# Kernel optimization log

Measured on AMD Instinct MI355X. Metric: run time of the kernel, lower is better.

Reference implementation:

```python
import math
import jax
import jax.numpy as jnp
from jax import lax
import numpy as np

D_MODEL = 1024
BATCH = 8
SEQ = 4096
DEPTH = 4

GRID_W = 64
CTX_LEN = 256
HEAD_DIM = 64
ROPE_BASE = 10000.0
LN_EPS = 1e-5

A_HEADS = D_MODEL // 256
A_KV_HEADS = A_HEADS // 2
A_GROUP = A_HEADS // A_KV_HEADS
A_WIDTH = A_HEADS * HEAD_DIM
A_KV_WIDTH = A_KV_HEADS * HEAD_DIM
WINDOW = 128

B_HEADS = 3 * D_MODEL // 512
B_QK_DIM = 32
B_V_DIM = 2 * B_QK_DIM
B_QK_WIDTH = B_HEADS * 2 * B_QK_DIM
B_WIDTH = B_HEADS * B_V_DIM
Q_BLOCK = 128

C_HEADS = 3 * D_MODEL // 512
C_WIDTH = C_HEADS * HEAD_DIM
C_GATE_WIDTH = 2 * 2 * C_HEADS
CHUNK = 64

D_MIX = A_WIDTH + B_WIDTH + C_WIDTH
D_IN = 2 * A_WIDTH + 2 * A_KV_WIDTH + 2 * B_QK_WIDTH + 2 * B_WIDTH + 5 * C_WIDTH + C_GATE_WIDTH

ALPHA = (2 * DEPTH) ** 0.25
BETA = (8 * DEPTH) ** -0.25


def layer_norm(x, g, b):
    xf = x.astype(jnp.float32)
    mu = xf.mean(-1, keepdims=True)
    var = jnp.mean(jnp.square(xf - mu), -1, keepdims=True)
    y = (xf - mu) * lax.rsqrt(var + LN_EPS)
    return (y * g.astype(jnp.float32) + b.astype(jnp.float32)).astype(x.dtype)


def rms_norm(x, g):
    xf = x.astype(jnp.float32)
    y = xf * lax.rsqrt(jnp.mean(jnp.square(xf), -1, keepdims=True) + LN_EPS)
    return (y * g.astype(jnp.float32)).astype(x.dtype)


def axial_rope_tables(n_tokens, dim):
    rows = n_tokens // GRID_W
    row = jnp.broadcast_to(jnp.arange(rows, dtype=jnp.float32)[:, None], (rows, GRID_W)).reshape(-1)
    col = jnp.broadcast_to(jnp.arange(GRID_W, dtype=jnp.float32)[None, :], (rows, GRID_W)).reshape(-1)
    n_freq = dim // 4
    inv = ROPE_BASE ** (-jnp.arange(n_freq, dtype=jnp.float32) / n_freq)
    ar = row[:, None] * inv
    ac = col[:, None] * inv
    ang = jnp.concatenate([ar, ar, ac, ac], -1)
    return jnp.cos(ang), jnp.sin(ang)


def apply_rope(x, tables):
    cos, sin = tables
    shp = (cos.shape[0],) + (1,) * (x.ndim - 3) + (cos.shape[1],)
    cos = cos.reshape(shp)
    sin = sin.reshape(shp)
    x1, x2, x3, x4 = jnp.split(x, 4, axis=-1)
    rot = jnp.concatenate([-x2, x1, -x4, x3], -1)
    return (x * cos + rot * sin).astype(x.dtype)


def sink_softmax(s, sink):
    m = jnp.maximum(s.max(-1, keepdims=True), sink)
    p = jnp.exp(s - m)
    return p / (p.sum(-1, keepdims=True) + jnp.exp(sink - m))


def window_attention(q, k, v, qc, kc, vc, sink, with_ctx):
    B, T = q.shape[:2]
    nb = T // WINDOW
    scale = HEAD_DIM ** -0.5
    sink = sink.astype(jnp.float32).reshape(A_KV_HEADS, A_GROUP)[:, :, None, None]
    qb = q.reshape(B, nb, WINDOW, A_KV_HEADS, A_GROUP, HEAD_DIM)
    pad = ((0, 0), (WINDOW, WINDOW), (0, 0), (0, 0))
    kp = jnp.pad(k, pad).reshape(B, nb + 2, WINDOW, A_KV_HEADS, HEAD_DIM)
    vp = jnp.pad(v, pad).reshape(B, nb + 2, WINDOW, A_KV_HEADS, HEAD_DIM)
    kb = jnp.concatenate([kp[:, :-2], kp[:, 1:-1], kp[:, 2:]], axis=2)
    vb = jnp.concatenate([vp[:, :-2], vp[:, 1:-1], vp[:, 2:]], axis=2)
    s_loc = jnp.einsum('bnqgrd,bnkgd->bngrqk', qb, kb, preferred_element_type=jnp.float32) * scale
    r = jnp.arange(WINDOW)[:, None]
    j = jnp.arange(3 * WINDOW)[None, :]
    rel = j - WINDOW - r
    kpos = jnp.arange(nb)[:, None, None] * WINDOW - WINDOW + j[None]
    mask = (jnp.abs(rel) <= WINDOW)[None] & (kpos >= 0) & (kpos < T)
    s_loc = jnp.where(mask[None, :, None, None], s_loc, -jnp.inf)
    s_ctx = jnp.einsum('bnqgrd,bkgd->bngrqk', qb, kc, preferred_element_type=jnp.float32) * scale
    p = sink_softmax(jnp.concatenate([s_loc, s_ctx], -1), sink)
    n_loc = 3 * WINDOW
    o = (jnp.einsum('bngrqk,bnkgd->bnqgrd', p[..., :n_loc].astype(v.dtype), vb)
         + jnp.einsum('bngrqk,bkgd->bnqgrd', p[..., n_loc:].astype(v.dtype), vc))
    y = o.reshape(B, T, A_WIDTH)
    yc = None
    if with_ctx:
        Cn = qc.shape[1]
        qcb = qc.reshape(B, Cn, A_KV_HEADS, A_GROUP, HEAD_DIM)
        sc = jnp.einsum('bqgrd,bkgd->bgrqk', qcb, kc, preferred_element_type=jnp.float32) * scale
        pc = sink_softmax(sc, sink)
        yc = jnp.einsum('bgrqk,bkgd->bqgrd', pc.astype(vc.dtype), vc).reshape(B, Cn, A_WIDTH)
    return y, yc


def diff_attention(q, k, v, qc, kc, vc, lam, lam_init, norm_g, with_ctx):
    B, T = q.shape[:2]
    scale = B_QK_DIM ** -0.5

    def attend(qblk, keys, vals):
        s = jnp.einsum('bqhmd,bkhmd->bhmqk', qblk, keys, preferred_element_type=jnp.float32) * scale
        p = jax.nn.softmax(s, axis=-1)
        pd = p[:, :, 0] - lam * p[:, :, 1]
        return jnp.einsum('bhqk,bkhv->bqhv', pd.astype(vals.dtype), vals)

    k_all = jnp.concatenate([k, kc], axis=1)
    v_all = jnp.concatenate([v, vc], axis=1)
    nb = T // Q_BLOCK
    q_blocks = jnp.moveaxis(q.reshape(B, nb, Q_BLOCK, B_HEADS, 2, B_QK_DIM), 1, 0)
    o = lax.map(lambda qb: attend(qb, k_all, v_all), q_blocks)
    o = jnp.moveaxis(o, 0, 1).reshape(B, T, B_HEADS, B_V_DIM)
    y = (rms_norm(o, norm_g) * (1.0 - lam_init)).reshape(B, T, B_WIDTH)
    yc = None
    if with_ctx:
        oc = attend(qc, kc, vc)
        yc = (rms_norm(oc, norm_g) * (1.0 - lam_init)).reshape(B, qc.shape[1], B_WIDTH)
    return y, yc


def mlstm_scan(q, k, v, i_pre, logf, state):
    B, H, T, d = q.shape
    nc = T // CHUNK

    def to_chunks(a):
        return jnp.moveaxis(a.reshape(a.shape[:2] + (nc, CHUNK) + a.shape[3:]), 2, 0)

    xs = (to_chunks(q), to_chunks(k), to_chunks(v), to_chunks(i_pre), to_chunks(logf))
    lower = jnp.tril(jnp.ones((CHUNK, CHUNK), dtype=bool))

    def step(carry, inp):
        Cm, n, m = carry
        qc, kc, vc, ic, fc = inp
        b = jnp.cumsum(fc, axis=-1)
        log_d = jnp.where(lower, b[..., :, None] - b[..., None, :] + ic[..., None, :], -jnp.inf)
        m_inter = b + m[..., None]
        m_t = jnp.maximum(m_inter, log_d.max(-1))
        dmat = jnp.exp(log_d - m_t[..., None])
        s = jnp.einsum('bhtd,bhsd->bhts', qc, kc) * dmat
        w_inter = jnp.exp(m_inter - m_t)
        num = w_inter[..., None] * jnp.einsum('bhvd,bhtd->bhtv', Cm, qc) + jnp.einsum('bhts,bhsv->bhtv', s, vc)
        den = w_inter * jnp.einsum('bhd,bhtd->bht', n, qc) + s.sum(-1)
        h = num / jnp.maximum(jnp.abs(den), jnp.exp(-m_t))[..., None]
        b_last = b[..., -1]
        log_w = b_last[..., None] - b + ic
        m_new = jnp.maximum(b_last + m, log_w.max(-1))
        w = jnp.exp(log_w - m_new[..., None])
        decay = jnp.exp(b_last + m - m_new)
        C_new = decay[..., None, None] * Cm + jnp.einsum('bhs,bhsv,bhsd->bhvd', w, vc, kc)
        n_new = decay[..., None] * n + jnp.einsum('bhs,bhsd->bhd', w, kc)
        return (C_new, n_new, m_new), h

    state, hs = lax.scan(step, state, xs)
    return jnp.moveaxis(hs, 0, 2).reshape(B, H, T, d), state


def mlstm_branch(q, k, v, o, gates, qc, kc, vc, oc, gates_c, i_bias, f_bias, norm_g):
    def prep(q, k, v, gates):
        bht = lambda a: jnp.transpose(a, (0, 2, 1, 3)).astype(jnp.float32)
        g = jnp.transpose(gates.astype(jnp.float32), (2, 3, 0, 4, 1))
        return bht(q), bht(k) * HEAD_DIM ** -0.5, bht(v), g

    ql, kl, vl, gl = prep(q, k, v, gates)
    qx, kx, vx, gx = prep(qc, kc, vc, gates_c)
    B, H, _, d = ql.shape
    zero = (jnp.zeros((B, H, d, d), jnp.float32), jnp.zeros((B, H, d), jnp.float32), jnp.zeros((B, H), jnp.float32))
    flip = lambda a: jnp.flip(a, axis=2)
    h_lat_dirs = []
    h_ctx_dirs = []
    for direction in range(2):
        ib = i_bias[direction].astype(jnp.float32)[:, None]
        fb = f_bias[direction].astype(jnp.float32)[:, None]
        lat = (ql, kl, vl, gl[direction, 0] + ib, jax.nn.log_sigmoid(gl[direction, 1] + fb))
        cx = (qx, kx, vx, gx[direction, 0] + ib, jax.nn.log_sigmoid(gx[direction, 1] + fb))
        if direction == 1:
            lat = tuple(flip(a) for a in lat)
            cx = tuple(flip(a) for a in cx)
        hx, st = mlstm_scan(*cx, zero)
        hl, _ = mlstm_scan(*lat, st)
        if direction == 1:
            hx, hl = flip(hx), flip(hl)
        h_lat_dirs.append(hl)
        h_ctx_dirs.append(hx)
    g = norm_g.reshape(C_HEADS, HEAD_DIM)

    def finish(h, o_gate):
        h = rms_norm(jnp.transpose(h, (0, 2, 1, 3)), g)
        return (h.reshape(h.shape[0], h.shape[1], C_WIDTH) * jax.nn.sigmoid(o_gate.astype(jnp.float32))).astype(q.dtype)

    return (finish(h_lat_dirs[0] + h_lat_dirs[1], o), finish(h_ctx_dirs[0] + h_ctx_dirs[1], oc))


def split_proj(p):
    sizes = (A_WIDTH, A_KV_WIDTH, A_KV_WIDTH, A_WIDTH,
             B_QK_WIDTH, B_QK_WIDTH, B_WIDTH, B_WIDTH,
             C_WIDTH, C_WIDTH, C_WIDTH, C_WIDTH, C_WIDTH, C_GATE_WIDTH)
    return jnp.split(p, np.cumsum(sizes)[:-1].tolist(), axis=-1)


def heads(t, *shape):
    return t.reshape(t.shape[:2] + shape)


def hybrid_layer(x, ctx, c, c_ctx, w_mod, b_mod, w_in, sink, lam_vec, lam_init, diff_g,
                 i_bias, f_bias, mlstm_g, w_out, ln_g, ln_b, rope_a, rope_b, with_ctx):
    mod = jax.nn.silu(c) @ w_mod + b_mod
    mod_c = jax.nn.silu(c_ctx) @ w_mod + b_mod
    shift, scale, gate = jnp.split(mod, 3, axis=-1)
    shift_c, scale_c, gate_c = jnp.split(mod_c, 3, axis=-1)
    h = x * (1.0 + scale[:, None]) + shift[:, None]
    hc = ctx * (1.0 + scale_c) + shift_c
    qa, ka, va, za, qb, kb, vb, zb, qm, km, vm, om, zm, gm = split_proj(h @ w_in)
    qa_c, ka_c, va_c, za_c, qb_c, kb_c, vb_c, zb_c, qm_c, km_c, vm_c, om_c, zm_c, gm_c = split_proj(hc @ w_in)

    ya, ya_c = window_attention(
        apply_rope(heads(qa, A_HEADS, HEAD_DIM), rope_a), apply_rope(heads(ka, A_KV_HEADS, HEAD_DIM), rope_a),
        heads(va, A_KV_HEADS, HEAD_DIM),
        heads(qa_c, A_HEADS, HEAD_DIM), heads(ka_c, A_KV_HEADS, HEAD_DIM), heads(va_c, A_KV_HEADS, HEAD_DIM),
        sink, with_ctx)

    lv = lam_vec.astype(jnp.float32)
    lam = jnp.exp(jnp.sum(lv[0] * lv[1])) - jnp.exp(jnp.sum(lv[2] * lv[3])) + lam_init
    yb, yb_c = diff_attention(
        apply_rope(heads(qb, B_HEADS, 2, B_QK_DIM), rope_b), apply_rope(heads(kb, B_HEADS, 2, B_QK_DIM), rope_b),
        heads(vb, B_HEADS, B_V_DIM),
        heads(qb_c, B_HEADS, 2, B_QK_DIM), heads(kb_c, B_HEADS, 2, B_QK_DIM), heads(vb_c, B_HEADS, B_V_DIM),
        lam, lam_init, diff_g, with_ctx)

    ym, ym_c = mlstm_branch(
# ... rest of the reference not shown
```

## Files before the change

kernel.hip:

```cpp
#include <hip/hip_runtime.h>
#include <hip/hip_cooperative_groups.h>
#include <cstdio>
namespace cg = cooperative_groups;

#ifndef LAYER_LOOP_PRAGMA
#define LAYER_LOOP_PRAGMA _Pragma("nounroll")
#endif
#ifndef ONE_LAUNCH
#define ONE_LAUNCH 1
#endif

typedef unsigned short u16;
typedef __attribute__((ext_vector_type(8))) short bf16x8;
typedef __attribute__((ext_vector_type(4))) short s16x4;
typedef __attribute__((ext_vector_type(16))) float f32x16;
typedef __attribute__((ext_vector_type(2))) float f32x2;
typedef __attribute__((ext_vector_type(2))) __bf16 bf2_t;
#define DI __device__ __forceinline__
#define MFMA(a, b, c) __builtin_amdgcn_mfma_f32_32x32x16_bf16((a), (b), (c), 0, 0, 0)

constexpr int DM = 1024, NBATCH = 8, SEQ = 4096, CTXL = 256, DEPTH = 4;
constexpr int NLAT = NBATCH * SEQ;
constexpr int NCTX = NBATCH * CTXL;
constexpr int NTOK = NLAT + NCTX;
constexpr int DIN = 4248, NPAD = 4352;
constexpr int PC = 3392;
constexpr int LDK = 1024;
constexpr int KVS = 4416;
constexpr int KVL = SEQ + CTXL;
constexpr int P_QA = 0, P_KA = 256, P_ZA = 384, P_QB = 640, P_KB = 1024, P_ZB = 1408, P_QM = 1792, P_KM = 2176, P_OM = 2560, P_ZM = 2944;
constexpr float LN_EPS = 1e-5f;
constexpr float ALPHA = 1.6817928305074290f;
constexpr float LOG2E = 1.4426950408889634f;

constexpr size_t SZ_WI = 4ull * NPAD * LDK * 2, SZ_WO = 4ull * 1024 * LDK * 2, SZ_MOD = 4ull * 9 * 3072 * 4;
constexpr size_t OFF_WI = 0;
constexpr size_t OFF_WO = OFF_WI + SZ_WI;
constexpr size_t OFF_MOD = OFF_WO + SZ_WO;
constexpr size_t OFF_TABA = OFF_MOD + SZ_MOD;
constexpr size_t OFF_TABB = OFF_TABA + 8192;
constexpr size_t OFF_LAM = OFF_TABB + 4096;
constexpr size_t OFF_CTR = OFF_LAM + 256;
constexpr size_t OFF_HY = OFF_CTR + 256;
constexpr size_t OFF_P = OFF_HY + (size_t)NTOK * LDK * 2;
constexpr size_t OFF_G = OFF_P + (size_t)NTOK * PC * 2;
constexpr size_t OFF_VAT = OFF_G + (size_t)NTOK * 24 * 4;
constexpr size_t OFF_VBT = OFF_VAT + (size_t)NBATCH * 2 * 64 * KVS * 2;
constexpr size_t OFF_KMT = OFF_VBT + (size_t)NBATCH * 6 * 64 * KVS * 2;
constexpr size_t OFF_VMT = OFF_KMT + (size_t)NBATCH * 6 * 64 * KVS * 2;
constexpr size_t OFF_HD = OFF_VMT + (size_t)NBATCH * 6 * 64 * KVS * 2;
constexpr size_t OFF_XC = OFF_HD + 2ull * NTOK * 384 * 2;
constexpr size_t OFF_BAR = OFF_XC + (size_t)NCTX * 1024 * 4;
constexpr size_t BAR_BYTES = 16384;
constexpr int BAR_FINRDY_W = 3500;
constexpr int BAR_MIXCTR_W = 3700;
constexpr size_t WS_END = OFF_BAR + BAR_BYTES;

struct Params {
    const float *x, *c, *ctx, *c_ctx, *w_mod, *b_mod, *w_in, *sink, *dlam, *dng, *ib, *fb, *mng, *w_out, *ln_g, *ln_b;
    float* out;
    char* ws;
};

constexpr int SMEM_BYTES = 75776;
constexpr int DYN_LDS = 2 * SMEM_BYTES + 64;

DI unsigned pk2(float a, float b) { f32x2 v = {a, b}; bf2_t r = __builtin_convertvector(v, bf2_t); return __builtin_bit_cast(unsigned, r); }
DI u16 f2bf(float a) { return (u16)(pk2(a, 0.f) & 0xffffu); }
DI float bf2f(u16 v) { return __uint_as_float(((unsigned)v) << 16); }
DI float bflo(unsigned v) { return __uint_as_float(v << 16); }
DI float bfhi(unsigned v) { return __uint_as_float(v & 0xffff0000u); }
DI int crow(int e, int h) { return (e & 3) + 8 * (e >> 2) + 4 * h; }
DI float silu_f(float v) { return v / (1.f + __expf(-v)); }
DI float sigmoid_f(float v) { return 1.f / (1.f + __expf(-v)); }
DI bf16x8 pack8(const f32x16& x, int s) {
    uint4 u;
    u.x = pk2(x[8 * s + 0], x[8 * s + 1]); u.y = pk2(x[8 * s + 2], x[8 * s + 3]);
    u.z = pk2(x[8 * s + 4], x[8 * s + 5]); u.w = pk2(x[8 * s + 6], x[8 * s + 7]);
    return __builtin_bit_cast(bf16x8, u);
}
DI bf16x8 ld8(const u16* p) { return __builtin_bit_cast(bf16x8, *(const uint4*)p); }
DI bf16x8 ld4x2(const u16* p0, const u16* p1) { uint2 a = *(const uint2*)p0, b = *(const uint2*)p1; uint4 u = {a.x, a.y, b.x, b.y}; return __builtin_bit_cast(bf16x8, u); }
DI int lane_id() { int l; asm volatile("v_mbcnt_lo_u32_b32 %0, -1, 0\n\tv_mbcnt_hi_u32_b32 %0, -1, %0" : "=v"(l)); return l; }
struct VBC;
DI int opaque_tid(const VBC& vc);
typedef __attribute__((address_space(3))) unsigned lds_u32;
struct VBC { lds_u32* cnt; unsigned gen; int* mail; int wid; };
DI int opaque_tid(const VBC& vc) { int t = ((vc.wid & 3) << 6) | lane_id(); asm volatile("" : "+v"(t)); return t; }
#define VBID ((int)(blockIdx.x * 2 + (vc.wid >> 2)))
#define VGRID ((int)(gridDim.x * 2))
DI void vb_sync(VBC& vc) {
    vc.gen += 4u;
    __builtin_amdgcn_fence(__ATOMIC_RELEASE, "workgroup");
    asm volatile("s_waitcnt lgkmcnt(0)" ::: "memory");
    if (lane_id() == 0) __hip_atomic_fetch_add(vc.cnt, 1u, __ATOMIC_RELAXED, __HIP_MEMORY_SCOPE_WORKGROUP);
    while (__hip_atomic_load(vc.cnt, __ATOMIC_RELAXED, __HIP_MEMORY_SCOPE_WORKGROUP) < vc.gen) __builtin_amdgcn_s_sleep(1);
    __builtin_amdgcn_fence(__ATOMIC_ACQUIRE, "workgroup");
}
#define VSYNC() vb_sync(vc)
DI float wave_sum(float v) { for (int o = 32; o > 0; o >>= 1) v += __shfl_xor(v, o); return v; }
DI float wave_max(float v) { for (int o = 32; o > 0; o >>= 1) v = fmaxf(v, __shfl_xor(v, o)); return v; }

DI int wi_src(int n, float& sc) {
    sc = 1.f;
    if (n >= DIN) return -1;
    if (n < 384) {
        int p = n & 63, base = n & ~63, d;
        if (p < 32) d = (p >> 1) + 16 * (p & 1); else { int q = p - 32; d = 32 + (q >> 1) + 16 * (q & 1); }
        if (n < 256) sc = 0.125f * LOG2E;
        return base + d;
    }
    if (n >= 768 && n < 1536) {
        int p = n & 31, base = n & ~31, d;
        if (p < 16) d = (p >> 1) + 8 * (p & 1); else { int q = p - 16; d = 16 + (q >> 1) + 8 * (q & 1); }
        if (n < 1152) sc = 0.17677669529663687f * LOG2E;
        return base + d;
    }
    if (n >= 2688 && n < 3072) sc = 0.125f;
    return n;
}

DI void sincos_d(double a, float& c, float& s) {
    const double TWO_PI = 6.283185307179586476925;
    double k = rint(a / TWO_PI);
    double r = a - k * TWO_PI;
    double r2 = r * r, ts = r, tc = 1.0, ss = r, cc = 1.0;
    for (int i = 1; i <= 13; ++i) {
        tc *= -r2 / (double)((2 * i - 1) * (2 * i)); cc += tc;
        ts *= -r2 / (double)((2 * i) * (2 * i + 1)); ss += ts;
    }
    c = (float)cc; s = (float)ss;
}

DI void phase_pro1(const Params& p, char* smem, VBC& vc) {
    const int tid = opaque_tid(vc);
    u16* WI = (u16*)(p.ws + OFF_WI);
    u16* WO = (u16*)(p.ws + OFF_WO);
    float* MOD = (float*)(p.ws + OFF_MOD);
    const long total_wi = 4L * 128 * NPAD, total_wo = 4L * 128 * 1024;
    for (long idx = (long)VBID * 256 + tid; idx < total_wi + total_wo; idx += (long)VGRID * 256) {
        if (idx < total_wi) {
            int n = (int)(idx % NPAD); long t = idx / NPAD; int kg = (int)(t % 128), l = (int)(t / 128);
            float sc; int src = wi_src(n, sc);
            uint4 o = {0u, 0u, 0u, 0u};
            if (src >= 0) {
                const float* w = p.w_in + ((size_t)l * 1024 + kg * 8) * DIN + src;
                float v[8];
#pragma unroll
                for (int i = 0; i < 8; ++i) v[i] = w[(size_t)i * DIN] * sc;
                o.x = pk2(v[0], v[1]); o.y = pk2(v[2], v[3]); o.z = pk2(v[4], v[5]); o.w = pk2(v[6], v[7]);
            }
            *(uint4*)(WI + ((size_t)l * NPAD + n) * LDK + kg * 8) = o;
        } else {
            long j = idx - total_wi;
            int n = (int)(j % 1024); long t = j / 1024; int kg = (int)(t % 128), l = (int)(t / 128);
            const float* w = p.w_out + ((size_t)l * 1024 + kg * 8) * 1024 + n;
            float v[8];
#pragma unroll
            for (int i = 0; i < 8; ++i) v[i] = w[(size_t)i * 1024];
            uint4 o; o.x = pk2(v[0], v[1]); o.y = pk2(v[2], v[3]); o.z = pk2(v[4], v[5]); o.w = pk2(v[6], v[7]);
            *(uint4*)(WO + ((size_t)l * 1024 + n) * LDK + kg * 8) = o;
        }
    }
    float* ssc = (float*)smem;
    float* red = ssc + 9 * 1024;
    bool have = false;
    for (int item = VBID; item < 384; item += VGRID) {
        if (!have) {
            for (int i = tid; i < 9216; i += 256) { int r = i >> 10, k = i & 1023; float v = r < 8 ? p.c[r * 1024 + k] : p.c_ctx[k]; ssc[i] = silu_f(v); }
            VSYNC(); have = true;
        }
        const int l = item / 96, n0 = (item % 96) * 32, nl = tid & 31, ks = tid >> 5;
        const float* w = p.w_mod + ((size_t)l * 1024 + ks * 128) * 3072 + n0 + nl;
        float acc[9];
#pragma unroll
        for (int r = 0; r < 9; ++r) acc[r] = 0.f;
#pragma unroll 8
        for (int k = 0; k < 128; ++k) {
            float wv = w[(size_t)k * 3072];
#pragma unroll
            for (int r = 0; r < 9; ++r) acc[r] += ssc[r * 1024 + ks * 128 + k] * wv;
        }
#pragma unroll
        for (int r = 0; r < 9; ++r) red[(ks * 9 + r) * 32 + nl] = acc[r];
        VSYNC();
        for (int o = tid; o < 288; o += 256) {
            int r = o >> 5, nn = o & 31; float s = p.b_mod[l * 3072 + n0 + nn];
            for (int k2 = 0; k2 < 8; ++k2) s += red[(k2 * 9 + r) * 32 + nn];
            MOD[((size_t)l * 9 + r) * 3072 + n0 + nn] = s;
        }
        VSYNC();
    }
    if (VBID == VGRID - 1) {
        float2* TA = (float2*)(p.ws + OFF_TABA); float2* TB = (float2*)(p.ws + OFF_TABB);
        for (int i = tid; i < 1536; i += 256) {
            int pos, j, nf; if (i < 1024) { pos = i >> 4; j = i & 15; nf = 16; } else { int q = i - 1024; pos = q >> 3; j = q & 7; nf = 8; }
            float inv = (float)exp(-(double)j / (double)nf * 9.210340371976184);
            float ang = (float)pos * inv;
            float c, s; sincos_d((double)ang, c, s);
            if (i < 1024) TA[i] = make_float2(c, s); else TB[i - 1024] = make_float2(c, s);
        }
        if (tid < 4) {
            const float* lv = p.dlam + tid * 128; float s0 = 0.f, s1 = 0.f;
            for (int i = 0; i < 32; ++i) { s0 += lv[i] * lv[32 + i]; s1 += lv[64 + i] * lv[96 + i]; }
            float li = (float)(0.8 - 0.6 * exp(-0.3 * (double)tid));
            float* L = (float*)(p.ws + OFF_LAM); L[tid * 2] = expf(s0) - expf(s1) + li; L[tid * 2 + 1] = li;
        }
        if (tid < 64) ((int*)(p.ws + OFF_CTR))[tid] = 0;
    }
}

DI void phase_pro2(const Params& p, const VBC& vc) {
    u16* H = (u16*)(p.ws + OFF_HY);
    const float* MOD = (const float*)(p.ws + OFF_MOD);
    const int tid = opaque_tid(vc);
    for (long idx = (long)VBID * 256 + tid; idx < (long)NTOK * 128; idx += (long)VGRID * 256) {
        int row = (int)(idx >> 7), kg = (int)(idx & 127);
        const float* src = row < NLAT ? p.x + (size_t)row * 1024 : p.ctx + (size_t)(row - NLAT) * 1024;
        int r = row < NLAT ? (row >> 12) : 8;
        const float* md = MOD + (size_t)r * 3072 + kg * 8;
        float4 a0 = *(const float4*)(src + kg * 8), a1 = *(const float4*)(src + kg * 8 + 4);
        float4 sh0 = *(const float4*)(md), sh1 = *(const float4*)(md + 4), sc0 = *(const float4*)(md + 1024), sc1 = *(const float4*)(md + 1028);
        uint4 o;
        o.x = pk2(a0.x * (1.f + sc0.x) + sh0.x, a0.y * (1.f + sc0.y) + sh0.y);
        o.y = pk2(a0.z * (1.f + sc0.z) + sh0.z, a0.w * (1.f + sc0.w) + sh0.w);
        o.z = pk2(a1.x * (1.f + sc1.x) + sh1.x, a1.y * (1.f + sc1.y) + sh1.y);
        o.w = pk2(a1.z * (1.f + sc1.z) + sh1.z, a1.w * (1.f + sc1.w) + sh1.w);
        *(uint4*)(H + (size_t)row * LDK + kg * 8) = o;
    }
}

namespace pg8 {
#define PG8_LAS __attribute__((address_space(3)))
typedef unsigned short bf16_t;
typedef float f32x4 __attribute__((ext_vector_type(4)));
constexpr int BM = 256, BK = 64, HALF = 128, HTB = HALF * BK * 2  , STAGE_BYTES = 8 * HTB, NXCD = 8, WGM = 8;
DI int lds_byte(int r, int c) { const int st = (r >> 4) * 2 + (c >> 5), rr = r & 15, cc = c & 31, ob = rr * 64 + cc * 2; return st * 1024 + (ob ^ (((ob >> 9) & 1) << 5)); }
DI void stage_rc(int b, int& R, int& C) { const int st = b / 1024, sb = b % 1024, swz = sb ^ (((sb >> 9) & 1) << 5); R = (st >> 1) * 16 + swz / 64; C = (st & 1) * 32 + (swz % 64) / 2; }
DI int perm32(int rho) { const int n = rho >> 4, i = rho & 15; return 8 * (i >> 2) + 4 * n + (i & 3); }
struct Unit { int pm, pn; };
struct Gemm { const bf16_t* A; const bf16_t* Bt; int M, N, K; };
struct StaticOrder {
    int nM, nN, nwg, G, c;
    DI void init(int M, int N, int G_, int c_) { nM = M / BM; nN = N / BM; nwg = nM * nN; G = G_; c = c_; }
// ... 539 lines not shown
            n_reg = decay * n_reg + nacc;
            s_b[lane] = bb; s_a[lane] = aa; s_mt[lane] = mt; s_wi[lane] = wi; s_nq[lane] = nq; s_n[lane] = n_reg;
            if (lane == 0) s_sc[0] = decay;
            m_state = m_new;
        }
        VSYNC();
        {
            const int t = tt * 32 + r;
            const float bt = s_b[t], mtt = s_mt[t], wit = s_wi[t];
            bf16x8 qfr[4];
#pragma unroll
            for (int ks = 0; ks < 4; ++ks) qfr[ks] = ld8(sQ + t * AST + ks * 16 + h * 8);
            bf16x8 pf[2][2];
            float dsum = 0.f;
            {
                f32x16 sx[2];
#pragma unroll
                for (int si = 0; si < 2; ++si)
#pragma unroll
                    for (int e = 0; e < 16; ++e) sx[si][e] = 0.f;
#pragma unroll
                for (int ks = 0; ks < 4; ++ks)
#pragma unroll
                    for (int si = 0; si < 2; ++si) sx[si] = MFMA(ld8(sK + (si * 32 + r) * AST + ks * 16 + h * 8), qfr[ks], sx[si]);
#pragma unroll
                for (int si = 0; si < 2; ++si) {
#pragma unroll
                    for (int e = 0; e < 16; ++e) {
                        const int sidx = si * 32 + crow(e, h);
                        const bool valid = dir ? (sidx >= t) : (sidx <= t);
                        const float dm = valid ? __expf(bt + s_a[sidx] - mtt) : 0.f;
                        const float pv = sx[si][e] * dm; sx[si][e] = pv; dsum += pv;
                    }
                    pf[si][0] = pack8(sx[si], 0); pf[si][1] = pack8(sx[si], 1);
                }
            }
            dsum += __shfl_xor(dsum, 32);
            f32x16 Z;
#pragma unroll
            for (int e = 0; e < 16; ++e) Z[e] = 0.f;
#pragma unroll
            for (int dt = 0; dt < 2; ++dt)
#pragma unroll
                for (int sp = 0; sp < 2; ++sp) {
                    const u16* qp = sQ + t * AST + dt * 32 + sp * 16 + 4 * h;
                    Z = MFMA(pack8(Cst[dt], sp), ld4x2(qp, qp + 8), Z);
                }
#pragma unroll
            for (int e = 0; e < 16; ++e) Z[e] *= wit;
#pragma unroll
            for (int kk = 0; kk < 4; ++kk) {
                const int si = kk >> 1, sp = kk & 1;
                Z = MFMA(ld8(sVT + (vh * 32 + r) * AST + si * 32 + sp * 16 + 8 * h), pf[si][sp], Z);
            }
            const float den = wit * s_nq[t] + dsum;
            const float inv = 1.f / fmaxf(fabsf(den), __expf(-mtt));
            u16* hp = HD + (size_t)(prow0 + t) * 384 + hd * 64 + vh * 32 + 4 * h;
#pragma unroll
            for (int g = 0; g < 4; ++g) st_bf4(hp + 8 * g, Z[4 * g] * inv, Z[4 * g + 1] * inv, Z[4 * g + 2] * inv, Z[4 * g + 3] * inv);
            const float decay = s_sc[0];
            bf16x8 wv[4];
#pragma unroll
            for (int ks = 0; ks < 4; ++ks) {
                uint4 vv = *(const uint4*)(sVT + (vh * 32 + r) * AST + ks * 16 + h * 8);
                float4 w0 = *(const float4*)(s_w + ks * 16 + 4 * h), w1 = *(const float4*)(s_w + ks * 16 + 8 + 4 * h);
                uint4 u;
                u.x = pk2(bflo(vv.x) * w0.x, bfhi(vv.x) * w0.y); u.y = pk2(bflo(vv.y) * w0.z, bfhi(vv.y) * w0.w);
                u.z = pk2(bflo(vv.z) * w1.x, bfhi(vv.z) * w1.y); u.w = pk2(bflo(vv.w) * w1.z, bfhi(vv.w) * w1.w);
                wv[ks] = __builtin_bit_cast(bf16x8, u);
            }
#pragma unroll
            for (int dt = 0; dt < 2; ++dt)
#pragma unroll
                for (int e = 0; e < 16; ++e) Cst[dt][e] *= decay;
#pragma unroll
            for (int ks = 0; ks < 4; ++ks)
#pragma unroll
                for (int dt = 0; dt < 2; ++dt) Cst[dt] = MFMA(ld8(sKT + (dt * 32 + r) * AST + ks * 16 + h * 8), wv[ks], Cst[dt]);
        }
        VSYNC();
    }
}

DI void fin_item(const Params& p, int layer, int b, int hd, int quarter, bool with_ctx, int tid) {
    const u16* P = (const u16*)(p.ws + OFF_P);
    const u16* HF = (const u16*)(p.ws + OFF_HD); const u16* HB = HF + (size_t)NTOK * 384;
    u16* Y = (u16*)(p.ws + OFF_HY);
    const float* gn = p.mng + layer * 384;
    const int nlat = 1024, nctx = with_ctx ? 64 : 0;
    for (int i = tid; i < (nlat + nctx) * 16; i += 256) {
        const int tl = i >> 4, q = i & 15, col = hd * 64 + q * 4;
        const int tok = tl < nlat ? b * SEQ + quarter * 1024 + tl : NLAT + b * CTXL + quarter * 64 + (tl - nlat);
        uint2 a = *(const uint2*)(HF + (size_t)tok * 384 + col), bq = *(const uint2*)(HB + (size_t)tok * 384 + col);
        float s0 = bflo(a.x) + bflo(bq.x), s1 = bfhi(a.x) + bfhi(bq.x), s2 = bflo(a.y) + bflo(bq.y), s3 = bfhi(a.y) + bfhi(bq.y);
        float ss = s0 * s0 + s1 * s1 + s2 * s2 + s3 * s3;
        ss += __shfl_xor(ss, 1); ss += __shfl_xor(ss, 2); ss += __shfl_xor(ss, 4); ss += __shfl_xor(ss, 8);
        const float rs = rsqrtf(ss * (1.f / 64.f) + LN_EPS);
        float4 gv = *(const float4*)(gn + col);
        uint2 o = *(const uint2*)(P + (size_t)tok * PC + P_OM + col), z = *(const uint2*)(P + (size_t)tok * PC + P_ZM + col);
        st_bf4(Y + (size_t)tok * LDK + 640 + col,
               s0 * rs * gv.x * sigmoid_f(bflo(o.x)) * silu_f(bflo(z.x)), s1 * rs * gv.y * sigmoid_f(bfhi(o.x)) * silu_f(bfhi(z.x)),
               s2 * rs * gv.z * sigmoid_f(bflo(o.y)) * silu_f(bflo(z.y)), s3 * rs * gv.w * sigmoid_f(bfhi(o.y)) * silu_f(bfhi(z.y)));
    }
}
DI int next_item(int* ctr, int* s_item, VBC& vc) {
    if ((vc.wid & 3) == 0 && lane_id() == 0) *s_item = atomicAdd(ctr, 1);
    VSYNC();
    int item = *s_item;
    VSYNC();
    return item;
}
DI void phase_mix(const Params& p, int layer, char* smem, VBC& vc) {
    int* const s_item_p = vc.mail;
    const int xcd = blockIdx.x & 7;
    int* ctr = (int*)(p.ws + OFF_BAR) + BAR_MIXCTR_W + layer * 24 + xcd;
    unsigned* fin_ready = (unsigned*)(p.ws + OFF_BAR) + BAR_FINRDY_W + layer * 48;
    const bool with_ctx = layer < DEPTH - 1;
    if ((vc.wid >> 2) == 0 && blockIdx.x < 96) { __builtin_amdgcn_s_setprio(3); mlstm_chain(p, layer, smem, vc, blockIdx.x); __builtin_amdgcn_s_setprio(0);
        asm volatile("s_waitcnt vmcnt(0)" ::: "memory");
        VSYNC();
        if ((vc.wid & 3) == 0 && lane_id() == 0) {
            __builtin_amdgcn_fence(__ATOMIC_RELEASE, "agent");
            asm volatile("s_waitcnt vmcnt(0)" ::: "memory");
            __hip_atomic_fetch_add(fin_ready + (blockIdx.x >> 1), 1u, __ATOMIC_RELAXED, __HIP_MEMORY_SCOPE_AGENT);
        }
    }
    const int nB = 6 * 32, nBc = with_ctx ? 6 * 2 : 0;
    while (true) {
        int item = next_item(ctr, s_item_p, vc);
        if (item >= nB + nBc) break;
        int k, qb;
        if (item < nB) { k = item >> 5; qb = item & 31; } else { item -= nB; k = item >> 1; qb = 32 + (item & 1); }
        const int pb = xcd + 8 * k;
        attn_item<2>(p, layer, smem, vc, pb / 6, pb % 6, qb);
    }
    const int nA = 2 * 64, nAc = with_ctx ? 2 * 4 : 0;
    while (true) {
        int item = next_item(ctr + 8, s_item_p, vc);
        if (item >= nA + nAc) break;
        int k, hl, qb;
        if (item < nA) { k = item >> 6; hl = (item >> 5) & 1; qb = item & 31; } else { item -= nA; k = item >> 2; hl = (item >> 1) & 1; qb = 32 + (item & 1); }
        const int pk = xcd + 8 * k;
        attn_item<1>(p, layer, smem, vc, pk >> 1, 2 * (pk & 1) + hl, qb);
    }
    {
        const int tid = opaque_tid(vc);
        while (true) {
            const int item = next_item(ctr + 16, s_item_p, vc);
            if (item >= 24) break;
            const int pb = xcd + 8 * (item >> 2);
            if (tid == 0) {
                unsigned spins = 0;
                while (__hip_atomic_load(fin_ready + pb, __ATOMIC_RELAXED, __HIP_MEMORY_SCOPE_AGENT) < 2u && ++spins < (1u << 22)) __builtin_amdgcn_s_sleep(8);
                __builtin_amdgcn_fence(__ATOMIC_ACQUIRE, "agent");
                asm volatile("s_waitcnt vmcnt(0)" ::: "memory");
            }
            VSYNC();
            fin_item(p, layer, pb / 6, pb % 6, item & 3, with_ctx, tid);
        }
    }
}

DI void phase_ln(const Params& p, int layer, const VBC& vc) {
    const int nrows = layer < DEPTH - 1 ? NTOK : NLAT;
    const float* MOD = (const float*)(p.ws + OFF_MOD);
    u16* H = (u16*)(p.ws + OFF_HY);
    const float* g = p.ln_g + layer * 1024; const float* bta = p.ln_b + layer * 1024;
    const int tid = opaque_tid(vc);
    const int lane = tid & 63, gw = VBID * 4 + (tid >> 6), nw = VGRID * 4;
    for (int row = gw; row < nrows; row += nw) {
        float* xr = row < NLAT ? p.out + (size_t)row * 1024 : (float*)(p.ws + OFF_XC) + (size_t)(row - NLAT) * 1024;
        float4 v[4];
        float s = 0.f;
#pragma unroll
        for (int j = 0; j < 4; ++j) { v[j] = *(const float4*)(xr + lane * 4 + 256 * j); s += v[j].x + v[j].y + v[j].z + v[j].w; }
        const float mean = wave_sum(s) * (1.f / 1024.f);
        float q = 0.f;
#pragma unroll
        for (int j = 0; j < 4; ++j) { v[j].x -= mean; v[j].y -= mean; v[j].z -= mean; v[j].w -= mean; q += v[j].x * v[j].x + v[j].y * v[j].y + v[j].z * v[j].z + v[j].w * v[j].w; }
        const float rstd = rsqrtf(wave_sum(q) * (1.f / 1024.f) + LN_EPS);
        const int r = row < NLAT ? (row >> 12) : 8;
        const float* md = MOD + ((size_t)(layer + 1) * 9 + r) * 3072;
#pragma unroll
        for (int j = 0; j < 4; ++j) {
            const int n = lane * 4 + 256 * j;
            float4 gv = *(const float4*)(g + n), bv = *(const float4*)(bta + n), o;
            o.x = v[j].x * rstd * gv.x + bv.x; o.y = v[j].y * rstd * gv.y + bv.y; o.z = v[j].z * rstd * gv.z + bv.z; o.w = v[j].w * rstd * gv.w + bv.w;
            *(float4*)(xr + n) = o;
            if (layer < DEPTH - 1) {
                float4 sh = *(const float4*)(md + n), sc = *(const float4*)(md + 1024 + n);
                st_bf4(H + (size_t)row * LDK + n, o.x * (1.f + sc.x) + sh.x, o.y * (1.f + sc.y) + sh.y, o.z * (1.f + sc.z) + sh.z, o.w * (1.f + sc.w) + sh.w);
            }
        }
    }
}

constexpr int NPHASE = 2 + 5 * DEPTH;
#define XB_TMO      128
#define XB_XCNT(j)  (256  + 64 * (j))
#define XB_XSUB(j)  (1280 + 64 * (j))
#define XB_XGEN(j)  (2304 + 64 * (j))
#define XB_TOP      3328
#define XB_TOPGEN   3392
#define XB_SPIN_CAP (1u << 18)
DI unsigned xb_ld(unsigned* q)              { return __hip_atomic_load(q, __ATOMIC_RELAXED, __HIP_MEMORY_SCOPE_AGENT); }
DI unsigned xb_add(unsigned* q, unsigned v) { return __hip_atomic_fetch_add(q, v, __ATOMIC_RELAXED, __HIP_MEMORY_SCOPE_AGENT); }
DI unsigned xb_xcc_id() { return (unsigned)__builtin_amdgcn_s_getreg((3 << 11) | 20) & 0xFu; }
#define XB_SPIN(cond, bar) do { unsigned _sp = 0; while (cond) { __builtin_amdgcn_s_sleep(1); \
    if ((++_sp & 255u) == 0u) { if (xb_ld(&(bar)[XB_TMO])) break; if (_sp > XB_SPIN_CAP) { atomicAdd(&(bar)[XB_TMO], 1u); break; } } } } while (0)
struct XcdBarrier { unsigned* bar; unsigned x; volatile lds_u32* st; };
DI XcdBarrier xcd_barrier_post(unsigned* bar, volatile lds_u32* st, int wid) {
    XcdBarrier b; b.bar = bar; b.x = xb_xcc_id(); b.st = st;
    if (wid == 0 && lane_id() == 0) (void)xb_add(&bar[XB_XCNT(b.x)], 1u);
    return b;
}
DI void xcd_barrier_complete(unsigned* bar, unsigned x, unsigned& nloc, unsigned& nx) {
    const unsigned G = gridDim.x;
    unsigned sum, cnt, mine, sp = 0u;
    for (;;) {
        sum = 0u; cnt = 0u; mine = 0u;
#pragma unroll
        for (unsigned j = 0; j < 16; ++j) { const unsigned c = xb_ld(&bar[XB_XCNT(j)]); sum += c; cnt += (c > 0u) ? 1u : 0u; mine = (j == x) ? c : mine; }
        if (sum == G) break;
        __builtin_amdgcn_s_sleep(1);
        if ((++sp & 255u) == 0u) { if (xb_ld(&bar[XB_TMO])) break; if (sp > XB_SPIN_CAP) { atomicAdd(&bar[XB_TMO], 1u); break; } }
    }
    nloc = mine > 0u ? mine : 1u; nx = cnt > 0u ? cnt : 1u;
}
DI void xcd_barrier(const XcdBarrier& b, int wid) {
    asm volatile("s_waitcnt vmcnt(0)" ::: "memory");
    __syncthreads();
    if (wid == 0 && lane_id() == 0) {
        unsigned* bar = b.bar;
        __builtin_amdgcn_s_waitcnt(0);
        unsigned nloc = b.st[0], nx = b.st[1];
        if (nloc == 0u) { xcd_barrier_complete(bar, b.x, nloc, nx); b.st[0] = nloc; b.st[1] = nx; }
        const unsigned old = xb_add(&bar[XB_XSUB(b.x)], 1u);
        const unsigned gen = old / nloc;
        if (old + 1u == (gen + 1u) * nloc) {
            __builtin_amdgcn_fence(__ATOMIC_RELEASE, "agent");
            asm volatile("s_waitcnt vmcnt(0)" ::: "memory");
            const unsigned og = xb_add(&bar[XB_TOP], 1u);
            const unsigned tg = og / nx;
            if (og + 1u == (tg + 1u) * nx) xb_add(&bar[XB_TOPGEN], 1u);
            else XB_SPIN(xb_ld(&bar[XB_TOPGEN]) == tg, bar);
            __builtin_amdgcn_fence(__ATOMIC_ACQUIRE, "agent");
            xb_add(&bar[XB_XGEN(b.x)], 1u);
            asm volatile("s_waitcnt vmcnt(0)" ::: "memory");
        } else {
            XB_SPIN(xb_ld(&bar[XB_XGEN(b.x)]) == gen, bar);
            __builtin_amdgcn_fence(__ATOMIC_ACQUIRE, "agent");
            asm volatile("s_waitcnt vmcnt(0)" ::: "memory");
        }
    }
    __syncthreads();
}

__global__ void __launch_bounds__(512, 2) hybrid_fwd(Params p, int lo, int hi) {
    extern __shared__ __attribute__((aligned(16))) unsigned char dyn_lds[];
    const int wid = __builtin_amdgcn_readfirstlane((int)(threadIdx.x >> 6));
    const int vb = wid >> 2;
    char* smem = (char*)dyn_lds + vb * SMEM_BYTES;
    unsigned* ctl = (unsigned*)(dyn_lds + 2 * SMEM_BYTES);
    if (wid == 0 && lane_id() < 16) ctl[lane_id()] = 0u;
    __syncthreads();
    VBC vc; vc.cnt = (lds_u32*)(ctl + vb); vc.gen = 0u; vc.mail = (int*)(ctl + 2 + vb); vc.wid = wid;
    const XcdBarrier xb = xcd_barrier_post((unsigned*)(p.ws + OFF_BAR), (volatile lds_u32*)(ctl + 4), wid);
#define RUN_PHASE(ph, call) do { if (lo <= (ph) && (ph) < hi) { call; if ((ph) + 1 < hi) { if ((ph) == 0) { asm volatile("s_waitcnt vmcnt(0)" ::: "memory"); cg::this_grid().sync(); } else xcd_barrier(xb, wid); } } } while (0)
    RUN_PHASE(0, phase_pro1(p, smem, vc));
    RUN_PHASE(1, phase_pro2(p, vc));
    LAYER_LOOP_PRAGMA
    for (int layer = 0; layer < DEPTH; ++layer) {
        RUN_PHASE(2 + 5 * layer, phase_gemm_in(p, layer, dyn_lds, wid));
        RUN_PHASE(3 + 5 * layer, phase_mix(p, layer, smem, vc));
        RUN_PHASE(5 + 5 * layer, phase_gemm_out(p, layer, dyn_lds, wid));
        RUN_PHASE(6 + 5 * layer, phase_ln(p, layer, vc));
    }
}

extern "C" void kernel_launch(void* const* d_in, const int* in_sizes, int n_in, void* d_out, int out_size, void* d_ws, size_t ws_size, hipStream_t stream) {
    static int grid = 0;
    if (grid == 0) {
        int dev = 0, cus = 0, per_cu = 0;
        hipGetDevice(&dev);
        hipDeviceGetAttribute(&cus, hipDeviceAttributeMultiprocessorCount, dev);
        (void)hipFuncSetAttribute((const void*)hybrid_fwd, hipFuncAttributeMaxDynamicSharedMemorySize, DYN_LDS);
        (void)hipOccupancyMaxActiveBlocksPerMultiprocessor(&per_cu, (const void*)hybrid_fwd, 512, DYN_LDS);
        per_cu = 1;
        grid = cus * per_cu;
        if (ws_size < WS_END || grid < 96) { fprintf(stderr, "workspace too small: %zu < %zu\n", ws_size, (size_t)WS_END); grid = -1; }
    }
    if (grid < 0) return;
    Params p{};
    p.x = (const float*)d_in[0]; p.c = (const float*)d_in[1]; p.ctx = (const float*)d_in[2]; p.c_ctx = (const float*)d_in[3];
    p.w_mod = (const float*)d_in[4]; p.b_mod = (const float*)d_in[5]; p.w_in = (const float*)d_in[6]; p.sink = (const float*)d_in[7];
    p.dlam = (const float*)d_in[8]; p.dng = (const float*)d_in[9]; p.ib = (const float*)d_in[10]; p.fb = (const float*)d_in[11];
    p.mng = (const float*)d_in[12]; p.w_out = (const float*)d_in[13]; p.ln_g = (const float*)d_in[14]; p.ln_b = (const float*)d_in[15];
    p.out = (float*)d_out; p.ws = (char*)d_ws;
#if ONE_LAUNCH
    hipMemsetAsync((char*)d_ws + OFF_BAR, 0, BAR_BYTES, stream);
    int lo = 0, hi = NPHASE;
    void* args[] = {&p, &lo, &hi};
    hipError_t e = hipLaunchCooperativeKernel((const void*)hybrid_fwd, dim3(grid), dim3(512), args, DYN_LDS, stream);
    if (e != hipSuccess) fprintf(stderr, "cooperative launch failed: %s (grid %d)\n", hipGetErrorString(e), grid);
#else
    for (int ph = 0; ph < NPHASE; ++ph) hipLaunchKernelGGL(hybrid_fwd, dim3(grid), dim3(512), DYN_LDS, stream, p, ph, ph + 1);
#endif
}
```

Before: 5.601 ms.

## Restore separate mLSTM finalize phase and tile weight conversion through LDS

Replaces the in-phase finalize work, which used per-pair readiness counters and spin-waits inside the mix phase, with a separate grid-wide phase_fin behind a barrier. The finalize work is now spread evenly over all tokens. The prologue weight transpose-and-convert is rewritten to stage 64x64 fp32 tiles in LDS so global reads are coalesced. The trade-off is an extra grid barrier per layer and the loss of overlap between finalize and attention, in exchange for removing spin-waits and fragile flag bookkeeping.

```diff
diff --git a/kernel.hip b/kernel.hip
--- a/kernel.hip
+++ b/kernel.hip
@@ -52,8 +52,6 @@
 constexpr size_t OFF_XC = OFF_HD + 2ull * NTOK * 384 * 2;
 constexpr size_t OFF_BAR = OFF_XC + (size_t)NCTX * 1024 * 4;
 constexpr size_t BAR_BYTES = 16384;
-constexpr int BAR_FINRDY_W = 3500;
-constexpr int BAR_MIXCTR_W = 3700;
 constexpr size_t WS_END = OFF_BAR + BAR_BYTES;
 
 struct Params {
@@ -137,29 +135,43 @@
     u16* WI = (u16*)(p.ws + OFF_WI);
     u16* WO = (u16*)(p.ws + OFF_WO);
     float* MOD = (float*)(p.ws + OFF_MOD);
-    const long total_wi = 4L * 128 * NPAD, total_wo = 4L * 128 * 1024;
-    for (long idx = (long)VBID * 256 + tid; idx < total_wi + total_wo; idx += (long)VGRID * 256) {
-        if (idx < total_wi) {
-            int n = (int)(idx % NPAD); long t = idx / NPAD; int kg = (int)(t % 128), l = (int)(t / 128);
-            float sc; int src = wi_src(n, sc);
-            uint4 o = {0u, 0u, 0u, 0u};
-            if (src >= 0) {
-                const float* w = p.w_in + ((size_t)l * 1024 + kg * 8) * DIN + src;
-                float v[8];
-#pragma unroll
-                for (int i = 0; i < 8; ++i) v[i] = w[(size_t)i * DIN] * sc;
-                o.x = pk2(v[0], v[1]); o.y = pk2(v[2], v[3]); o.z = pk2(v[4], v[5]); o.w = pk2(v[6], v[7]);
-            }
-            *(uint4*)(WI + ((size_t)l * NPAD + n) * LDK + kg * 8) = o;
-        } else {
-            long j = idx - total_wi;
-            int n = (int)(j % 1024); long t = j / 1024; int kg = (int)(t % 128), l = (int)(t / 128);
-            const float* w = p.w_out + ((size_t)l * 1024 + kg * 8) * 1024 + n;
-            float v[8];
-#pragma unroll
-            for (int i = 0; i < 8; ++i) v[i] = w[(size_t)i * 1024];
-            uint4 o; o.x = pk2(v[0], v[1]); o.y = pk2(v[2], v[3]); o.z = pk2(v[4], v[5]); o.w = pk2(v[6], v[7]);
-            *(uint4*)(WO + ((size_t)l * 1024 + n) * LDK + kg * 8) = o;
+    {
+        float* tile = (float*)smem;
+        const int kk = tid >> 4, c4 = (tid & 15) * 4;
+        const int nn = tid >> 2, kc = (tid & 3) * 16;
+        constexpr int T_IN = (NPAD / 64) * 16, T_OUT = 16 * 16, T_LAYER = T_IN + T_OUT;
+        for (int t = VBID; t < 4 * T_LAYER; t += VGRID) {
+            const int l = t / T_LAYER, rem = t - l * T_LAYER;
+            const bool is_in = rem < T_IN;
+            const int r2 = is_in ? rem : rem - T_IN;
+            const int n0 = (r2 >> 4) * 64, k0 = (r2 & 15) * 64;
+            const int ncols = is_in ? DIN : 1024;
+            const float* w = is_in ? p.w_in + ((size_t)l * 1024 + k0) * DIN + n0 : p.w_out + ((size_t)l * 1024 + k0) * 1024 + n0;
+#pragma unroll
+            for (int i = 0; i < 4; ++i) {
+                const int k = kk + 16 * i;
+                float4 v = {0.f, 0.f, 0.f, 0.f};
+                if (n0 + c4 + 3 < ncols) v = *(const float4*)(w + (size_t)k * ncols + c4);
+                tile[k * 65 + c4] = v.x; tile[k * 65 + c4 + 1] = v.y; tile[k * 65 + c4 + 2] = v.z; tile[k * 65 + c4 + 3] = v.w;
+            }
+            VSYNC();
+            {
+                const int n = n0 + nn;
+                float sc = 1.f; int src = n;
+                if (is_in) src = wi_src(n, sc);
+                const int lc = src - n0;
+                uint4 o0 = {0u, 0u, 0u, 0u}, o1 = {0u, 0u, 0u, 0u};
+                if (src >= 0) {
+                    float v[16];
+#pragma unroll
+                    for (int j = 0; j < 16; ++j) v[j] = tile[(kc + j) * 65 + lc] * sc;
+                    o0.x = pk2(v[0], v[1]); o0.y = pk2(v[2], v[3]); o0.z = pk2(v[4], v[5]); o0.w = pk2(v[6], v[7]);
+                    o1.x = pk2(v[8], v[9]); o1.y = pk2(v[10], v[11]); o1.z = pk2(v[12], v[13]); o1.w = pk2(v[14], v[15]);
+                }
+                u16* dst = (is_in ? WI + ((size_t)l * NPAD + n) * LDK : WO + ((size_t)l * 1024 + n) * LDK) + k0 + kc;
+                *(uint4*)dst = o0; *(uint4*)(dst + 8) = o1;
+            }
+            VSYNC();
         }
     }
     float* ssc = (float*)smem;
@@ -865,15 +877,48 @@
     }
 }
 
-DI void fin_item(const Params& p, int layer, int b, int hd, int quarter, bool with_ctx, int tid) {
+DI int next_item(int* ctr, int* s_item, VBC& vc) {
+    if ((vc.wid & 3) == 0 && lane_id() == 0) *s_item = atomicAdd(ctr, 1);
+    VSYNC();
+    int item = *s_item;
+    VSYNC();
+    return item;
+}
+DI void phase_mix(const Params& p, int layer, char* smem, VBC& vc) {
+    int* const s_item_p = vc.mail;
+    const int xcd = blockIdx.x & 7;
+    int* ctr = (int*)(p.ws + OFF_CTR) + layer * 16 + xcd;
+    const bool with_ctx = layer < DEPTH - 1;
+    if ((vc.wid >> 2) == 0 && blockIdx.x < 96) { __builtin_amdgcn_s_setprio(3); mlstm_chain(p, layer, smem, vc, blockIdx.x); __builtin_amdgcn_s_setprio(0); }
+    const int nB = 6 * 32, nBc = with_ctx ? 6 * 2 : 0;
+    while (true) {
+        int item = next_item(ctr, s_item_p, vc);
+        if (item >= nB + nBc) break;
+        int k, qb;
+        if (item < nB) { k = item >> 5; qb = item & 31; } else { item -= nB; k = item >> 1; qb = 32 + (item & 1); }
+        const int pb = xcd + 8 * k;
+        attn_item<2>(p, layer, smem, vc, pb / 6, pb % 6, qb);
+    }
+    const int nA = 2 * 64, nAc = with_ctx ? 2 * 4 : 0;
+    while (true) {
+        int item = next_item(ctr + 8, s_item_p, vc);
+        if (item >= nA + nAc) break;
+        int k, hl, qb;
+        if (item < nA) { k = item >> 6; hl = (item >> 5) & 1; qb = item & 31; } else { item -= nA; k = item >> 2; hl = (item >> 1) & 1; qb = 32 + (item & 1); }
+        const int pk = xcd + 8 * k;
+        attn_item<1>(p, layer, smem, vc, pk >> 1, 2 * (pk & 1) + hl, qb);
+    }
+}
+
+DI void phase_fin(const Params& p, int layer, const VBC& vc) {
+    const int ntok = layer < DEPTH - 1 ? NTOK : NLAT;
     const u16* P = (const u16*)(p.ws + OFF_P);
     const u16* HF = (const u16*)(p.ws + OFF_HD); const u16* HB = HF + (size_t)NTOK * 384;
     u16* Y = (u16*)(p.ws + OFF_HY);
     const float* gn = p.mng + layer * 384;
-    const int nlat = 1024, nctx = with_ctx ? 64 : 0;
-    for (int i = tid; i < (nlat + nctx) * 16; i += 256) {
-        const int tl = i >> 4, q = i & 15, col = hd * 64 + q * 4;
-        const int tok = tl < nlat ? b * SEQ + quarter * 1024 + tl : NLAT + b * CTXL + quarter * 64 + (tl - nlat);
+    const int tid = opaque_tid(vc);
+    for (long idx = (long)VBID * 256 + tid; idx < (long)ntok * 96; idx += (long)VGRID * 256) {
+        const int tok = (int)(idx / 96), rem = (int)(idx % 96), hd = rem >> 4, q = rem & 15, col = hd * 64 + q * 4;
         uint2 a = *(const uint2*)(HF + (size_t)tok * 384 + col), bq = *(const uint2*)(HB + (size_t)tok * 384 + col);
         float s0 = bflo(a.x) + bflo(bq.x), s1 = bfhi(a.x) + bfhi(bq.x), s2 = bflo(a.y) + bflo(bq.y), s3 = bfhi(a.y) + bfhi(bq.y);
         float ss = s0 * s0 + s1 * s1 + s2 * s2 + s3 * s3;
@@ -884,63 +929,6 @@
         st_bf4(Y + (size_t)tok * LDK + 640 + col,
                s0 * rs * gv.x * sigmoid_f(bflo(o.x)) * silu_f(bflo(z.x)), s1 * rs * gv.y * sigmoid_f(bfhi(o.x)) * silu_f(bfhi(z.x)),
                s2 * rs * gv.z * sigmoid_f(bflo(o.y)) * silu_f(bflo(z.y)), s3 * rs * gv.w * sigmoid_f(bfhi(o.y)) * silu_f(bfhi(z.y)));
-    }
-}
-DI int next_item(int* ctr, int* s_item, VBC& vc) {
-    if ((vc.wid & 3) == 0 && lane_id() == 0) *s_item = atomicAdd(ctr, 1);
-    VSYNC();
-    int item = *s_item;
-    VSYNC();
-    return item;
-}
-DI void phase_mix(const Params& p, int layer, char* smem, VBC& vc) {
-    int* const s_item_p = vc.mail;
-    const int xcd = blockIdx.x & 7;
-    int* ctr = (int*)(p.ws + OFF_BAR) + BAR_MIXCTR_W + layer * 24 + xcd;
-    unsigned* fin_ready = (unsigned*)(p.ws + OFF_BAR) + BAR_FINRDY_W + layer * 48;
-    const bool with_ctx = layer < DEPTH - 1;
-    if ((vc.wid >> 2) == 0 && blockIdx.x < 96) { __builtin_amdgcn_s_setprio(3); mlstm_chain(p, layer, smem, vc, blockIdx.x); __builtin_amdgcn_s_setprio(0);
-        asm volatile("s_waitcnt vmcnt(0)" ::: "memory");
-        VSYNC();
-        if ((vc.wid & 3) == 0 && lane_id() == 0) {
-            __builtin_amdgcn_fence(__ATOMIC_RELEASE, "agent");
-            asm volatile("s_waitcnt vmcnt(0)" ::: "memory");
-            __hip_atomic_fetch_add(fin_ready + (blockIdx.x >> 1), 1u, __ATOMIC_RELAXED, __HIP_MEMORY_SCOPE_AGENT);
-        }
-    }
-    const int nB = 6 * 32, nBc = with_ctx ? 6 * 2 : 0;
-    while (true) {
-        int item = next_item(ctr, s_item_p, vc);
-        if (item >= nB + nBc) break;
-        int k, qb;
-        if (item < nB) { k = item >> 5; qb = item & 31; } else { item -= nB; k = item >> 1; qb = 32 + (item & 1); }
-        const int pb = xcd + 8 * k;
-        attn_item<2>(p, layer, smem, vc, pb / 6, pb % 6, qb);
-    }
-    const int nA = 2 * 64, nAc = with_ctx ? 2 * 4 : 0;
-    while (true) {
-        int item = next_item(ctr + 8, s_item_p, vc);
-        if (item >= nA + nAc) break;
-        int k, hl, qb;
-        if (item < nA) { k = item >> 6; hl = (item >> 5) & 1; qb = item & 31; } else { item -= nA; k = item >> 2; hl = (item >> 1) & 1; qb = 32 + (item & 1); }
-        const int pk = xcd + 8 * k;
-        attn_item<1>(p, layer, smem, vc, pk >> 1, 2 * (pk & 1) + hl, qb);
-    }
-    {
-        const int tid = opaque_tid(vc);
-        while (true) {
-            const int item = next_item(ctr + 16, s_item_p, vc);
-            if (item >= 24) break;
-            const int pb = xcd + 8 * (item >> 2);
-            if (tid == 0) {
-                unsigned spins = 0;
-                while (__hip_atomic_load(fin_ready + pb, __ATOMIC_RELAXED, __HIP_MEMORY_SCOPE_AGENT) < 2u && ++spins < (1u << 22)) __builtin_amdgcn_s_sleep(8);
-                __builtin_amdgcn_fence(__ATOMIC_ACQUIRE, "agent");
-                asm volatile("s_waitcnt vmcnt(0)" ::: "memory");
-            }
-            VSYNC();
-            fin_item(p, layer, pb / 6, pb % 6, item & 3, with_ctx, tid);
-        }
     }
 }
 
@@ -1056,6 +1044,7 @@
     for (int layer = 0; layer < DEPTH; ++layer) {
         RUN_PHASE(2 + 5 * layer, phase_gemm_in(p, layer, dyn_lds, wid));
         RUN_PHASE(3 + 5 * layer, phase_mix(p, layer, smem, vc));
+        RUN_PHASE(4 + 5 * layer, phase_fin(p, layer, vc));
         RUN_PHASE(5 + 5 * layer, phase_gemm_out(p, layer, dyn_lds, wid));
         RUN_PHASE(6 + 5 * layer, phase_ln(p, layer, vc));
     }
```

Measured after the change: 5.549 ms (median of 2 runs). About the same (-0.9%).
